# Performance work log

Hardware: AMD Instinct MI355X
Metric: run time of the kernel (lower is better)

The kernel has to match this reference:

```python
import math
import jax, jax.numpy as jnp
from jax import lax

D_MODEL = 2048
BATCH = 4
SEQ = 2048
DEPTH = 4

HEAD_DIM = 128
MEM_LEN = 256
MEM_HEADS = 4
A_HEADS = 6
A_PATTERNS = ((128, 1), (512, 4), (2048, 16))
B_HEADS = 6
MOBA_BLOCK = 256
MOBA_TOPK = 3
MOBA_QCHUNK = 32
C_HEADS = 24
C_KV_HEADS = 3
C_HEAD_DIM = 64
C_WINDOW = 128
BAND_BLOCK = 128
ROPE_THETA = 10000.0
EPS = 1e-6
NEG = -1e30

EVEN_WIDTH = (A_HEADS + B_HEADS + MEM_HEADS) * HEAD_DIM
ODD_WIDTH = C_HEADS * C_HEAD_DIM + MEM_HEADS * HEAD_DIM
EVEN_SPLITS = [A_HEADS * HEAD_DIM] * 3 + [B_HEADS * HEAD_DIM] * 3 + [MEM_HEADS * HEAD_DIM, EVEN_WIDTH]
ODD_SPLITS = [C_HEADS * C_HEAD_DIM, C_KV_HEADS * C_HEAD_DIM, C_KV_HEADS * C_HEAD_DIM, MEM_HEADS * HEAD_DIM, ODD_WIDTH]
EVEN_IN = sum(EVEN_SPLITS)
ODD_IN = sum(ODD_SPLITS)
EVEN_OFFSETS = [sum(EVEN_SPLITS[:i + 1]) for i in range(len(EVEN_SPLITS) - 1)]
ODD_OFFSETS = [sum(ODD_SPLITS[:i + 1]) for i in range(len(ODD_SPLITS) - 1)]


def rmsnorm(x, g):
    xf = x.astype(jnp.float32)
    y = xf * lax.rsqrt(jnp.mean(xf * xf, axis=-1, keepdims=True) + EPS)
    return (y * g.astype(jnp.float32)).astype(x.dtype)


def rope(x, pos):
    d = x.shape[-1]
    half = d // 2
    inv_freq = jnp.exp(jnp.arange(half, dtype=jnp.float32) * (-2.0 * math.log(ROPE_THETA) / d))
    ang = pos.astype(jnp.float32)[:, None, :, None] * inv_freq
    cos, sin = jnp.cos(ang), jnp.sin(ang)
    xf = x.astype(jnp.float32)
    x1, x2 = xf[..., :half], xf[..., half:]
    return jnp.concatenate([x1 * cos - x2 * sin, x2 * cos + x1 * sin], axis=-1).astype(x.dtype)


def split_heads(t, n):
    b, s, _ = t.shape
    return t.reshape(b, s, n, -1).transpose(0, 2, 1, 3)


def merge_heads(t):
    b, h, s, d = t.shape
    return t.transpose(0, 2, 1, 3).reshape(b, s, h * d)


def banded_attention(q, k, v, max_dist, sink=None):
    n, r, L, d = q.shape
    blk = BAND_BLOCK
    nb = -(-L // blk)
    pad = nb * blk - L
    qp = jnp.pad(q, ((0, 0), (0, 0), (0, pad), (0, 0))).reshape(n, r, nb, blk, d)
    kc = jnp.pad(k, ((0, 0), (0, pad), (0, 0))).reshape(n, nb, blk, d)
    vc = jnp.pad(v, ((0, 0), (0, pad), (0, 0))).reshape(n, nb, blk, d)
    kb = jnp.concatenate([jnp.pad(kc[:, :-1], ((0, 0), (1, 0), (0, 0), (0, 0))), kc], axis=2)
    vb = jnp.concatenate([jnp.pad(vc[:, :-1], ((0, 0), (1, 0), (0, 0), (0, 0))), vc], axis=2)
    s = jnp.einsum('nrbqd,nbkd->nrbqk', qp, kb, preferred_element_type=jnp.float32) * (d ** -0.5)
    qi = jnp.arange(blk)[:, None]
    ki = jnp.arange(2 * blk)[None, :]
    dist = qi + blk - ki
    k_abs = jnp.arange(nb)[:, None, None] * blk - blk + ki[None]
    mask = ((dist >= 0) & (dist <= max_dist))[None] & (k_abs >= 0)
    s = jnp.where(mask, s, NEG)
    lse = jax.nn.logsumexp(s, axis=-1)
    if sink is not None:
        lse = jnp.logaddexp(lse, sink[:, :, None, None])
    p = jnp.exp(s - lse[..., None])
    out = jnp.einsum('nrbqk,nbkd->nrbqd', p.astype(v.dtype), vb)
    return out.reshape(n, r, nb * blk, d)[:, :, :L], lse.reshape(n, r, nb * blk)[:, :, :L]


def dilated_mixture_attention(q, k, v):
    b, h, s, d = q.shape
    outs, lses = [], []
    for window, dil in A_PATTERNS:
        L = s // dil

        def fold(t):
            return t.reshape(b, h, L, dil, d).transpose(0, 1, 3, 2, 4).reshape(b * h * dil, L, d)

        o, l = banded_attention(fold(q)[:, None], fold(k), fold(v), window // dil)
        outs.append(o[:, 0].reshape(b, h, dil, L, d).transpose(0, 1, 3, 2, 4).reshape(b, h, s, d))
        lses.append(l[:, 0].reshape(b, h, dil, L).transpose(0, 1, 3, 2).reshape(b, h, s))
    w = jax.nn.softmax(jnp.stack(lses), axis=0)
    out = jnp.einsum('gbhs,gbhsd->bhsd', w, jnp.stack(outs).astype(jnp.float32))
    return out.astype(q.dtype)


def moba_attention(q, k, v):
    b, h, s, d = q.shape
    scale = d ** -0.5
    nblk = -(-s // MOBA_BLOCK)
    sp = nblk * MOBA_BLOCK
    kp = jnp.pad(k, ((0, 0), (0, 0), (0, sp - s), (0, 0)))
    vp = jnp.pad(v, ((0, 0), (0, 0), (0, sp - s), (0, 0)))
    kblk = kp.reshape(b, h, nblk, MOBA_BLOCK, d)
    vblk = vp.reshape(b, h, nblk, MOBA_BLOCK, d)
    kmean = jnp.mean(kblk.astype(jnp.float32), axis=3)
    gate = jnp.einsum('bhsd,bhnd->bhsn', q.astype(jnp.float32), kmean)
    own = jnp.arange(s) // MOBA_BLOCK
    past = jnp.arange(nblk)[None, :] < own[:, None]
    gate = jnp.where(past, gate, NEG)
    topk = min(MOBA_TOPK, nblk)
    _, sel = lax.top_k(gate, topk)
    sel_valid = jnp.arange(topk)[None, :] < own[:, None]
    qc = MOBA_QCHUNK
    nq = s // qc
    nsel = topk * MOBA_BLOCK
    bi = jnp.arange(b)[:, None, None]
    hi = jnp.arange(h)[None, :, None]

    def chunk(args):
        c, q_c, sel_c, valid_c = args
        flat = sel_c.reshape(b, h, qc * topk)
        k_sel = kblk[bi, hi, flat].reshape(b, h, qc, nsel, d)
        v_sel = vblk[bi, hi, flat].reshape(b, h, qc, nsel, d)
        s_sel = jnp.einsum('bhqd,bhqkd->bhqk', q_c, k_sel, preferred_element_type=jnp.float32) * scale
        s_sel = jnp.where(jnp.repeat(valid_c, MOBA_BLOCK, axis=1), s_sel, NEG)
        start = (c * qc) // MOBA_BLOCK * MOBA_BLOCK
        k_own = lax.dynamic_slice_in_dim(kp, start, MOBA_BLOCK, axis=2)
        v_own = lax.dynamic_slice_in_dim(vp, start, MOBA_BLOCK, axis=2)
        s_own = jnp.einsum('bhqd,bhkd->bhqk', q_c, k_own, preferred_element_type=jnp.float32) * scale
        qpos = c * qc + jnp.arange(qc)
        kpos = start + jnp.arange(MOBA_BLOCK)
        s_own = jnp.where(kpos[None, :] <= qpos[:, None], s_own, NEG)
        p = jax.nn.softmax(jnp.concatenate([s_sel, s_own], axis=-1), axis=-1).astype(v.dtype)
        return (jnp.einsum('bhqk,bhqkd->bhqd', p[..., :nsel], v_sel)
                + jnp.einsum('bhqk,bhkd->bhqd', p[..., nsel:], v_own))

    xs = (jnp.arange(nq),
          q.reshape(b, h, nq, qc, d).transpose(2, 0, 1, 3, 4),
          sel.reshape(b, h, nq, qc, topk).transpose(2, 0, 1, 3, 4),
          sel_valid.reshape(nq, qc, topk))
    out = lax.map(chunk, xs)
    return out.transpose(1, 2, 0, 3, 4).reshape(b, h, s, d)


def swa_sink_attention(q, k, v, sinks):
    b, hq, s, d = q.shape
    g = k.shape[1]
    r = hq // g
    sink = jnp.broadcast_to(sinks.astype(jnp.float32).reshape(1, g, r), (b, g, r)).reshape(b * g, r)
    o, _ = banded_attention(q.reshape(b * g, r, s, d), k.reshape(b * g, s, d), v.reshape(b * g, s, d),
                            C_WINDOW - 1, sink)
    return o.reshape(b, hq, s, d)


def memory_attention(q, mk, mv):
    s = jnp.einsum('bhsd,bhmd->bhsm', q, mk, preferred_element_type=jnp.float32) * (q.shape[-1] ** -0.5)
    p = jax.nn.softmax(s, axis=-1).astype(mv.dtype)
    return jnp.einsum('bhsm,bhmd->bhsd', p, mv)


def memory_kv(mem_n, w_mem_kv):
    mk, mv = jnp.split(mem_n @ w_mem_kv, 2, axis=-1)
    return split_heads(mk, MEM_HEADS), split_heads(mv, MEM_HEADS)


def even_mixer(h, pos, mem_n, w_in, w_mem_kv, w_out):
    qa, ka, va, qb, kb, vb, qm, gate = jnp.split(h @ w_in, EVEN_OFFSETS, axis=-1)
    mk, mv = memory_kv(mem_n, w_mem_kv)
    ya = dilated_mixture_attention(rope(split_heads(qa, A_HEADS), pos), rope(split_heads(ka, A_HEADS), pos),
                                   split_heads(va, A_HEADS))
    yb = moba_attention(rope(split_heads(qb, B_HEADS), pos), rope(split_heads(kb, B_HEADS), pos),
                        split_heads(vb, B_HEADS))
    ym = memory_attention(split_heads(qm, MEM_HEADS), mk, mv)
    y = jnp.concatenate([merge_heads(ya), merge_heads(yb), merge_heads(ym)], axis=-1) * jax.nn.silu(gate)
    return y @ w_out


def odd_mixer(h, pos, mem_n, w_in, w_mem_kv, w_out, sinks):
    qc, kc, vc, qm, gate = jnp.split(h @ w_in, ODD_OFFSETS, axis=-1)
    mk, mv = memory_kv(mem_n, w_mem_kv)
    yc = swa_sink_attention(rope(split_heads(qc, C_HEADS), pos), rope(split_heads(kc, C_KV_HEADS), pos),
                            split_heads(vc, C_KV_HEADS), sinks)
    ym = memory_attention(split_heads(qm, MEM_HEADS), mk, mv)
    y = jnp.concatenate([merge_heads(yc), merge_heads(ym)], axis=-1) * jax.nn.silu(gate)
    return y @ w_out


def setup_inputs(seed: int = 0) -> dict:
    key = jax.random.key(seed)
    ks = jax.random.split(key, 16)
    n_even = (DEPTH + 1) // 2
    n_odd = DEPTH // 2
    f32 = jnp.float32
    x = jax.random.normal(ks[0], (BATCH, SEQ, D_MODEL), f32)
    mem = jax.random.normal(ks[1], (BATCH, MEM_LEN, D_MODEL), f32)
    offset = jax.random.randint(ks[2], (BATCH, 1), 0, 4096, dtype=jnp.int32)
    positions = (jnp.arange(SEQ, dtype=jnp.int32)[None, :] + offset).astype(jnp.int32)
    din = D_MODEL ** -0.5
    return {
        'x': x,
        'mem': mem,
        'positions': positions,
        'even_norm': 1.0 + 0.02 * jax.random.normal(ks[3], (n_even, D_MODEL), f32),
        'even_w_in': jax.random.normal(ks[4], (n_even, D_MODEL, EVEN_IN), f32) * din,
        'even_w_mem_kv': jax.random.normal(ks[5], (n_even, D_MODEL, 2 * MEM_HEADS * HEAD_DIM), f32) * din,
        'even_w_out': jax.random.normal(ks[6], (n_even, EVEN_WIDTH, D_MODEL), f32) * EVEN_WIDTH ** -0.5,
        'odd_norm': 1.0 + 0.02 * jax.random.normal(ks[7], (n_odd, D_MODEL), f32),
        'odd_w_in': jax.random.normal(ks[8], (n_odd, D_MODEL, ODD_IN), f32) * din,
        'odd_w_mem_kv': jax.random.normal(ks[9], (n_odd, D_MODEL, 2 * MEM_HEADS * HEAD_DIM), f32) * din,
        'odd_w_out': jax.random.normal(ks[10], (n_odd, ODD_WIDTH, D_MODEL), f32) * ODD_WIDTH ** -0.5,
        'odd_sinks': 0.5 * jax.random.normal(ks[11], (n_odd, C_HEADS), f32),
        'mem_norm': 1.0 + 0.02 * jax.random.normal(ks[12], (D_MODEL,), f32),
        'final_norm': 1.0 + 0.02 * jax.random.normal(ks[13], (D_MODEL,), f32),
    }


def reference(x, mem, positions, even_norm, even_w_in, even_w_mem_kv, even_w_out,
              odd_norm, odd_w_in, odd_w_mem_kv, odd_w_out, odd_sinks, mem_norm, final_norm):
    mem_n = rmsnorm(mem, mem_norm)
    for layer in range(DEPTH):
        i = layer // 2
        if layer % 2 == 0:
            x = x + even_mixer(rmsnorm(x, even_norm[i]), positions, mem_n,
                               even_w_in[i], even_w_mem_kv[i], even_w_out[i])
        else:
            x = x + odd_mixer(rmsnorm(x, odd_norm[i]), positions, mem_n,
                              odd_w_in[i], odd_w_mem_kv[i], odd_w_out[i], odd_sinks[i])
    return rmsnorm(x, final_norm)
```

## Files before the change

kernel.hip:

```cpp
#include <hip/hip_runtime.h>
#include <cstdio>
#include <cstdint>

#ifndef AN_MASK
#define AN_MASK 63
#endif
#ifndef MK_PER_PHASE
#define MK_PER_PHASE 0
#endif

namespace {
#define LAS __attribute__((address_space(3)))
#define GAS __attribute__((address_space(1)))
typedef unsigned short bf16_t;
typedef short bf16x8 __attribute__((ext_vector_type(8)));
typedef short s16x4 __attribute__((ext_vector_type(4)));
typedef float f32x4 __attribute__((ext_vector_type(4)));
typedef float f32x16 __attribute__((ext_vector_type(16)));
typedef unsigned u32x4 __attribute__((ext_vector_type(4)));
typedef GAS unsigned gu32;
#define RLX_AGENT __ATOMIC_RELAXED, __HIP_MEMORY_SCOPE_AGENT
#define LDS_WAIT() asm volatile("s_waitcnt lgkmcnt(0)" ::: "memory")
#define VM_WAIT() asm volatile("s_waitcnt vmcnt(0)" ::: "memory")
#define SBAR() __builtin_amdgcn_sched_barrier(0)

constexpr int BATCH = 4, SEQ = 2048, DM = 2048, NTOK = BATCH * SEQ, MEML = 256, NMEM = BATCH * MEML;
constexpr int EVEN_N = 7168, ODD_N = 4480, ODD_NP = 4608;
constexpr int KDIM = 2048;
constexpr float EPS = 1e-6f;
constexpr int NWAVES = 8;

constexpr size_t MiB = 1u << 20;
constexpr size_t WS_CTL = 0, CTL_ZERO_BYTES = 1 * MiB;
constexpr size_t WS_WIN_E0 = 1 * MiB, WS_WIN_E1 = 29 * MiB, WS_WIN_O0 = 57 * MiB, WS_WIN_O1 = 75 * MiB;
constexpr size_t WS_WOUT = 93 * MiB;
constexpr size_t WS_WMKV = 125 * MiB;
constexpr size_t WS_XB = 141 * MiB;
constexpr size_t WS_QKV = 173 * MiB;
constexpr size_t WS_Y = 285 * MiB;
constexpr size_t WS_OG = 317 * MiB;
constexpr size_t WS_LSE = 353 * MiB;
constexpr size_t WS_MKV = 354 * MiB;
constexpr size_t WS_MEMN = 362 * MiB;
constexpr size_t WS_CS128 = 366 * MiB;
constexpr size_t WS_CS64 = 370 * MiB;
constexpr size_t WS_END = 372 * MiB;
constexpr int CW_BAR = 4096;
constexpr int CW_SSQ = 16384;
constexpr int CW_KM = 65536;
constexpr int CW_Q = 131072;
static_assert((CW_Q + 64 * 8) * 4 <= (int)CTL_ZERO_BYTES, "ctl");

constexpr int RING_BYTES = 131072;
constexpr int LDSCTL_OFF = RING_BYTES, MISC_OFF = LDSCTL_OFF + 320;
constexpr int LDS_BYTES = 147456;

__device__ __forceinline__ unsigned f2bf(float f) { unsigned u = __builtin_bit_cast(unsigned, f); return (u + 0x7fffu + ((u >> 16) & 1u)) >> 16; }
__device__ __forceinline__ unsigned pk2(float lo, float hi) { return f2bf(lo) | (f2bf(hi) << 16); }
__device__ __forceinline__ unsigned cvt_pk_bf16(float lo, float hi) { unsigned r; asm volatile("v_cvt_pk_bf16_f32 %0, %1, %2" : "=v"(r) : "v"(lo), "v"(hi)); return r; }
__device__ __forceinline__ float bflo(unsigned w) { return __builtin_bit_cast(float, w << 16); }
__device__ __forceinline__ float bfhi(unsigned w) { return __builtin_bit_cast(float, w & 0xffff0000u); }

constexpr int BM = 256, BK = 64, HALF = 128, HTB = HALF * BK * 2, NXCD = 8, WGM = 8;
__device__ __forceinline__ int lds_byte(int r, int c) { const int st = (r >> 4) * 2 + (c >> 5), rr = r & 15, cc = c & 31, ob = rr * 64 + cc * 2; return st * 1024 + (ob ^ (((ob >> 9) & 1) << 5)); }
__device__ __forceinline__ void stage_rc(int b, int& R, int& C) { const int st = b / 1024, sb = b % 1024, swz = sb ^ (((sb >> 9) & 1) << 5); R = (st >> 1) * 16 + swz / 64; C = (st & 1) * 32 + (swz % 64) / 2; }
__device__ __forceinline__ int perm32(int rho) { const int n = rho >> 4, i = rho & 15; return 8 * (i >> 2) + 4 * n + (i & 3); }

struct Unit { int pm, pn, s; };
enum { EM_PLAIN = 0, EM_INPROJ = 1, EM_OUTPROJ = 2 };
struct GemmP { const bf16_t* A; const bf16_t* Bt; int mode, l; unsigned char* ws; const float* xin; float* out; };
__device__ __forceinline__ void tile_of(int wgid, int nM, int nN, int& pm, int& pn) {
    const int nwg = nM * nN; { const int q = nwg / NXCD, r = nwg % NXCD, xcd = wgid % NXCD, off = wgid / NXCD; wgid = (xcd < r ? xcd * (q + 1) : r * (q + 1) + (xcd - r) * q) + off; }
    const int nig = WGM * nN, gid = wgid / nig, fm = gid * WGM, gsz = (nM - fm) < WGM ? (nM - fm) : WGM;
    pm = fm + ((wgid % nig) % gsz); pn = (wgid % nig) / gsz;
}
struct Order {
    int nwg0, nwg1, nM0, nN0, G, c;
    __device__ __forceinline__ bool next(int i, Unit& u) const {
        const int L = i * G + c; if (L >= nwg0 + nwg1) return false;
        if (L < nwg0) { u.s = 0; tile_of(L, nM0, nN0, u.pm, u.pn); } else { u.s = 1; tile_of(L - nwg0, 4, 16, u.pm, u.pn); }
        return true;
    }
};

__device__ __forceinline__ void epi_run(const GemmP& P, const f32x4 (&acc)[2][2][4][2], const Unit& u, int wr, int wc, int fr, int fq) {
    const int row0 = u.pm * BM + wr * 64 + fr;
    const int colt = u.pn * BM + wc * 32 + 8 * fq;
    const int mode = u.s ? EM_PLAIN : P.mode;
    unsigned char* ws = P.ws;
    if (mode == EM_PLAIN) {
        bf16_t* O = (bf16_t*)(ws + WS_MKV);
#pragma unroll
        for (int ai = 0; ai < 2; ++ai)
#pragma unroll
            for (int m = 0; m < 4; ++m) { bf16_t* rowp = O + (size_t)(row0 + ai * HALF + m * 16) * 4096 + colt;
#pragma unroll
                for (int bj = 0; bj < 2; ++bj) { const f32x4 v0 = acc[ai][bj][m][0], v1 = acc[ai][bj][m][1];
                    u32x4 w; w.x = cvt_pk_bf16(v0[0], v0[1]); w.y = cvt_pk_bf16(v0[2], v0[3]); w.z = cvt_pk_bf16(v1[0], v1[1]); w.w = cvt_pk_bf16(v1[2], v1[3]);
                    *(u32x4*)(rowp + bj * HALF) = w; } }
    } else if (mode == EM_INPROJ) {
        const int l = P.l, odd = l & 1, ldo = odd ? ODD_NP : EVEN_N;
        bf16_t* O = (bf16_t*)(ws + WS_QKV);
        const float* ssq = (const float*)(ws + WS_CTL) + CW_SSQ + l * NTOK;
        const float* cs128 = (const float*)(ws + WS_CS128); const float* cs64 = (const float*)(ws + WS_CS64);
        float* km = (float*)(ws + WS_CTL) + CW_KM + (size_t)(l >> 1) * (4 * 6 * 8 * 128);
        int kind; bool kmean = false;
        if (odd) { kind = (u.pn <= 6) ? 2 : (u.pn <= 9 ? 0 : 3); }
        else { kind = (u.pn < 6) ? 1 : (u.pn < 9 ? 0 : (u.pn < 15 ? 1 : (u.pn < 20 ? 0 : 3))); kmean = (u.pn >= 12 && u.pn < 15); }
        float ks[2][8];
#pragma unroll
        for (int bj = 0; bj < 2; ++bj)
#pragma unroll
            for (int e = 0; e < 8; ++e) ks[bj][e] = 0.f;
#pragma unroll
        for (int ai = 0; ai < 2; ++ai)
#pragma unroll
            for (int m = 0; m < 4; ++m) {
                const int row = row0 + ai * HALF + m * 16;
                const float rs = __builtin_amdgcn_rsqf(ssq[row] * (1.0f / DM) + EPS);
                f32x4 cs = {1.f, 1.f, 1.f, 1.f}, sn = {0.f, 0.f, 0.f, 0.f};
                if (kind == 1) { const float* t = cs128 + (size_t)row * 128 + (16 * wc + 4 * fq); cs = *(const f32x4*)t; sn = *(const f32x4*)(t + 64); }
                else if (kind == 2) { const float* t = cs64 + (size_t)row * 64 + (16 * (wc & 1) + 4 * fq); cs = *(const f32x4*)t; sn = *(const f32x4*)(t + 32); }
                bf16_t* rowp = O + (size_t)row * ldo + colt;
#pragma unroll
                for (int bj = 0; bj < 2; ++bj) {
                    f32x4 v0 = acc[ai][bj][m][0] * rs, v1 = acc[ai][bj][m][1] * rs;
                    if (kind == 1 || kind == 2) { const f32x4 o0 = v0 * cs - v1 * sn, o1 = v1 * cs + v0 * sn; v0 = o0; v1 = o1; }
                    else if (kind == 3) {
#pragma unroll
                        for (int j = 0; j < 4; ++j) { v0[j] = v0[j] * __builtin_amdgcn_rcpf(1.0f + __builtin_amdgcn_exp2f(-1.4426950408889634f * v0[j]));
                                                      v1[j] = v1[j] * __builtin_amdgcn_rcpf(1.0f + __builtin_amdgcn_exp2f(-1.4426950408889634f * v1[j])); }
                    }
                    if (kmean) {
#pragma unroll
                        for (int j = 0; j < 4; ++j) { ks[bj][j] += v0[j]; ks[bj][4 + j] += v1[j]; }
                    }
                    u32x4 w; w.x = cvt_pk_bf16(v0[0], v0[1]); w.y = cvt_pk_bf16(v0[2], v0[3]); w.z = cvt_pk_bf16(v1[0], v1[1]); w.w = cvt_pk_bf16(v1[2], v1[3]);
                    *(u32x4*)(rowp + bj * HALF) = w;
                }
            }
        if (kmean) {
#pragma unroll
            for (int bj = 0; bj < 2; ++bj)
#pragma unroll
                for (int e = 0; e < 8; ++e) { float s = ks[bj][e]; s += __shfl_xor(s, 1); s += __shfl_xor(s, 2); s += __shfl_xor(s, 4); s += __shfl_xor(s, 8); ks[bj][e] = s; }
            if (fr == 0) {
                const int b = u.pm >> 3, n = u.pm & 7;
#pragma unroll
                for (int bj = 0; bj < 2; ++bj) { const int h = (u.pn - 12) * 2 + bj; float* dst = km + ((size_t)((b * 6 + h) * 8 + n)) * 128 + wc * 32 + 8 * fq;
#pragma unroll
                    for (int e = 0; e < 8; ++e) atomicAdd(dst + e, ks[bj][e]); }
            }
        }
    } else {
        const int l = P.l;
        const float* xres = (l == 0) ? P.xin : (const float*)P.out; float* xout = P.out;
        bf16_t* xb = (bf16_t*)(ws + WS_XB); const bool wxb = (l != 3);
        float* ssq_out = (float*)(ws + WS_CTL) + CW_SSQ + (l + 1) * NTOK;
#pragma unroll
        for (int ai = 0; ai < 2; ++ai)
#pragma unroll
            for (int m = 0; m < 4; ++m) {
                const int row = row0 + ai * HALF + m * 16; float ss = 0.f;
#pragma unroll
                for (int bj = 0; bj < 2; ++bj) {
                    const size_t off = (size_t)row * DM + colt + bj * HALF;
                    const f32x4 a = *(const f32x4*)(xres + off), b = *(const f32x4*)(xres + off + 4);
                    const f32x4 v0 = acc[ai][bj][m][0] + a, v1 = acc[ai][bj][m][1] + b;
                    *(f32x4*)(xout + off) = v0; *(f32x4*)(xout + off + 4) = v1;
                    if (wxb) { u32x4 w; w.x = cvt_pk_bf16(v0[0], v0[1]); w.y = cvt_pk_bf16(v0[2], v0[3]); w.z = cvt_pk_bf16(v1[0], v1[1]); w.w = cvt_pk_bf16(v1[2], v1[3]); *(u32x4*)(xb + off) = w; }
                    ss += (v0[0] * v0[0] + v0[1] * v0[1]) + (v0[2] * v0[2] + v0[3] * v0[3]) + (v1[0] * v1[0] + v1[1] * v1[1]) + (v1[2] * v1[2] + v1[3] * v1[3]);
                }
                ss += __shfl_xor(ss, 16); ss += __shfl_xor(ss, 32);
                if (fq == 0) atomicAdd(ssq_out + row, ss);
            }
    }
}

__device__ __forceinline__ void gemm_phase(LAS unsigned char* lds, const GemmP& P, const Order& S, const int tid) {
    const int wid = __builtin_amdgcn_readfirstlane(tid >> 6), lane = tid & 63, wr = wid >> 2, wc = wid & 3, fr = lane & 15, fq = lane >> 4;
    constexpr int K = KDIM, nt = K / BK;
    unsigned voffA[2], voffB[2];
#pragma unroll
    for (int i = 0; i < 2; ++i) { int R, C; stage_rc(tid * 16 + i * 8192, R, C); const int Rb = (R & ~31) + perm32(R & 31);
        voffA[i] = (unsigned)(R * K + C) * 2u; voffB[i] = (unsigned)(Rb * K + C) * 2u; }
    constexpr size_t kstep = (size_t)(BK * 2);
    constexpr size_t hstep = (size_t)HALF * K * 2;
    constexpr size_t tstep = 2 * hstep;
    const unsigned ldsw = (unsigned)wid * 1024u;
    const int aoff = lds_byte(wr * 64 + fr, fq * 8), boff = lds_byte(wc * 32 + fr, fq * 8);
#define PG8_SA(b, h) (((b) * 2 + (h)) * HTB)
#define PG8_SB(b, h) ((4 + (b) * 2 + (h)) * HTB)
#define PG8_STAGE(bufoff, gbase, voff) do { _Pragma("unroll") for (int _i = 0; _i < 2; ++_i) \
        __builtin_amdgcn_global_load_lds((const unsigned*)((const char*)(gbase) + (voff)[_i]), (LAS unsigned*)(lds + (bufoff) + ldsw + _i * 8192), 16, 0, 0); } while (0)
#define PG8_LDA(dst, b, h) do { _Pragma("unroll") for (int m = 0; m < 4; ++m) _Pragma("unroll") for (int k = 0; k < 2; ++k) dst[m][k] = *(const LAS bf16x8*)(lds + PG8_SA(b, h) + aoff + m * 2048 + k * 1024); } while (0)
#define PG8_LDB(dst, b, h) do { _Pragma("unroll") for (int n = 0; n < 2; ++n) _Pragma("unroll") for (int k = 0; k < 2; ++k) dst[n][k] = *(const LAS bf16x8*)(lds + PG8_SB(b, h) + boff + n * 2048 + k * 1024); } while (0)
#define PG8_MMA(ai, bj, At, Bt) do { __builtin_amdgcn_s_setprio(1); _Pragma("unroll") for (int m = 0; m < 4; ++m) _Pragma("unroll") for (int n = 0; n < 2; ++n) _Pragma("unroll") for (int k = 0; k < 2; ++k) \
        acc[ai][bj][m][n] = __builtin_amdgcn_mfma_f32_16x16x32_bf16(Bt[n][k], At[m][k], acc[ai][bj][m][n], 0, 0, 0); __builtin_amdgcn_s_setprio(0); } while (0)
#define PG8_WAIT_V(n) asm volatile("s_waitcnt vmcnt(" #n ")" ::: "memory")
#define PG8_WAIT_L(n) asm volatile("s_waitcnt lgkmcnt(" #n ")" ::: "memory")
#define PG8_BAR __builtin_amdgcn_s_barrier()
#define PG8_SCHED __builtin_amdgcn_sched_barrier(0)
    Unit cur, nxt; int ui = 0;
    if (!S.next(0, cur)) return;
    f32x4 acc[2][2][4][2];
#pragma unroll
    for (int a = 0; a < 2; ++a)
#pragma unroll
// ... 316 lines not shown
            asm volatile("s_waitcnt vmcnt(0)" ::: "memory");
            const unsigned og = xb_add(&bar[XB_TOP], 1u);
            const unsigned tg = og / nx;
            if (og + 1u == (tg + 1u) * nx) xb_add(&bar[XB_TOPGEN], 1u);
            else XB_SPIN(xb_ld(&bar[XB_TOPGEN]) == tg, bar);
            __builtin_amdgcn_fence(__ATOMIC_ACQUIRE, "agent");
            xb_add(&bar[XB_XGEN(b.x)], 1u);
            asm volatile("s_waitcnt vmcnt(0)" ::: "memory");
        } else {
            XB_SPIN(xb_ld(&bar[XB_XGEN(b.x)]) == gen, bar);
            __builtin_amdgcn_fence(__ATOMIC_ACQUIRE, "agent");
            asm volatile("s_waitcnt vmcnt(0)" ::: "memory");
        }
    }
    __syncthreads();
}

__device__ __forceinline__ float wave_sum(float v) {
#pragma unroll
    for (int o = 1; o < 64; o <<= 1) v += __shfl_xor(v, o);
    return v;
}
__device__ __forceinline__ int phys_even(int n) {
    if (n >= 4608) return n;
    const int seg = n / 768; if (seg == 2 || seg == 5) return n;
    const int i = n & 127, hb = n - i, ii = i & 63, g = ii >> 2, e = (ii & 3) + ((i >> 6) << 2);
    return hb + 8 * g + e;
}
__device__ __forceinline__ int phys_odd(int n) {
    if (n < 1728) { const int i = n & 63, hb = n - i, ii = i & 31, g = ii >> 2, e = (ii & 3) + ((i >> 5) << 2); return hb + 8 * g + e; }
    if (n < 1920) return n + 64;
    return n + 128;
}
__device__ __forceinline__ void transpose_item(const float* W, int N, const float* gk, bf16_t* WT, int mapkind, int rowoff, LAS float* scr, int item, int lane) {
    const int nblk = N / 32, kb = item / nblk, nb = item % nblk, k0 = 64 * kb, n0 = 32 * nb;
#pragma unroll 8
    for (int i = 0; i < 32; ++i) { const int kk = 2 * i + (lane >> 5); float w = W[(size_t)(k0 + kk) * N + n0 + (lane & 31)]; if (gk) w *= gk[k0 + kk]; scr[kk * 33 + (lane & 31)] = w; }
    LDS_WAIT(); asm volatile("" ::: "memory");
    const int c = lane & 7;
#pragma unroll
    for (int j = 0; j < 4; ++j) { const int n = (lane >> 3) + 8 * j; const LAS float* s = scr + (8 * c) * 33 + n;
        const int nl = n0 + n; const int p = (mapkind == 1 ? phys_even(nl) : (mapkind == 2 ? phys_odd(nl) : nl)) + rowoff;
        u32x4 o; o.x = pk2(s[0 * 33], s[1 * 33]); o.y = pk2(s[2 * 33], s[3 * 33]); o.z = pk2(s[4 * 33], s[5 * 33]); o.w = pk2(s[6 * 33], s[7 * 33]);
        *(u32x4*)(WT + (size_t)p * KDIM + k0 + 8 * c) = o; }
    LDS_WAIT(); asm volatile("" ::: "memory");
}

struct Args {
    const float* x; const float* mem; const int* pos;
    const float* even_norm; const float* even_w_in; const float* even_w_mkv; const float* even_w_out;
    const float* odd_norm; const float* odd_w_in; const float* odd_w_mkv; const float* odd_w_out; const float* odd_sinks;
    const float* mem_norm; const float* final_norm;
    float* out; unsigned char* ws;
    int ph_lo, ph_hi;
};
constexpr int N_PHASES = 18;

__device__ __forceinline__ bool decode_main(int idx, int l, int wave, AU& u) {
    const int odd = l & 1;
    u.koff1 = 32; u.kstep = 64; u.moba_n = -1; u.band = 1 << 28; u.causal = 1; u.kvsel = 0; u.kd1 = 0; u.pair = 0; u.whalf = 0; u.kmoff = 0;
    if (!odd) {
        if (idx < 192) {
            const int n = 7 - idx / 24, bh = idx % 24, b = bh / 6, h = bh % 6; const int tb = b * SEQ * EVEN_N;
            u.qoff = tb + 2304 + h * 128; u.qs = EVEN_N; u.koff = tb + 3072 + h * 128; u.voff = tb + 3840 + h * 128; u.ks = EVEN_N;
            u.L = SEQ; u.qrow_w = 256 * n + 32 * wave; u.kt0 = 0; u.nsteps = 4 * (n + 1); u.moba_n = n;
            u.kmoff = (l >> 1) * (4 * 6 * 8 * 128) + ((b * 6 + h) * 8) * 128;
        } else if (idx < 576) {
            const int i = idx - 192, pat = i / 192, j = i % 192, bh = j % 24, rr = j / 24, b = bh / 6, h = bh % 6;
            const int dil = pat ? 4 : 1, res = pat ? (rr & 3) : 0, kblk = pat ? (rr >> 2) : rr;
            const int tb = (b * SEQ + res) * EVEN_N;
            u.qoff = tb + h * 128; u.qs = dil * EVEN_N; u.koff = tb + 768 + h * 128; u.voff = tb + 1536 + h * 128; u.ks = dil * EVEN_N;
            u.L = SEQ / dil; u.qrow_w = 256 * kblk + 32 * wave; u.kt0 = (256 * kblk - 128) < 0 ? 0 : (256 * kblk - 128); u.nsteps = (256 * kblk + 256 - u.kt0) / 64; u.band = 128;
        } else if (idx < 704) {
            const int i = idx - 576, b = i / 32, hm = (i / 8) % 4, blk = i % 8;
            u.qoff = b * SEQ * EVEN_N + 4608 + hm * 128; u.qs = EVEN_N;
            u.kvsel = 1; u.koff = b * MEML * 4096 + l * 1024 + hm * 128; u.voff = u.koff + 512; u.ks = 4096;
            u.L = MEML; u.qrow_w = 256 * blk + 32 * wave; u.kt0 = 0; u.nsteps = 4; u.causal = 0;
        } else {
// ... 36 lines not shown
        if (idx < 128) { const int i = idx, b = i / 32, hm = (i / 8) % 4;
            e.epi = 1; e.ooff = b * SEQ * DM + 1536 + hm * 128; e.os = DM; e.goff = b * SEQ * ODD_NP + 2560 + 1536 + hm * 128; e.gs = ODD_NP;
        } else { const int i = idx - 128, b = i / 192, g = (i / 64) % 3, hq = 8 * g + wave;
            e.epi = 1; e.ooff = b * SEQ * DM + hq * 64; e.os = DM; e.goff = b * SEQ * ODD_NP + 2560 + hq * 64; e.gs = ODD_NP;
            e.has_sink = 1; e.sink = sinks[(l >> 1) * 24 + hq];
        }
    }
}

}

typedef __attribute__((address_space(4))) const Args* KArgs;
#define LAUNDER_S(p) asm volatile("" : "+s"(p))

__global__ void __launch_bounds__(NWAVES * 64, 2) fwd_kernel(Args args_unused) {
    extern __shared__ __attribute__((aligned(16))) unsigned char lds_raw[];
    LAS unsigned char* lds = (LAS unsigned char*)lds_raw;
    volatile LAS unsigned* MISC = (volatile LAS unsigned*)(lds + MISC_OFF);
    const int tid0 = threadIdx.x;
    const int G = gridDim.x; const int bx = blockIdx.x; const int vcu = (G % 8 == 0) ? (bx % 8) * (G / 8) + bx / 8 : bx;
    const KArgs ka0 = (KArgs)__builtin_amdgcn_kernarg_segment_ptr();
    for (int i = tid0; i < (LDS_BYTES - LDSCTL_OFF) / 4; i += NWAVES * 64) ((LAS unsigned*)(lds + LDSCTL_OFF))[i] = 0u;
    __syncthreads();
    XcdBarrier bar; { unsigned char* ws0 = ka0->ws; bar.bar = (unsigned*)(ws0 + WS_CTL) + CW_BAR; bar.x = 0; bar.st = nullptr;
        if (!MK_PER_PHASE) bar = xcd_barrier_post((unsigned*)(ws0 + WS_CTL) + CW_BAR, MISC + 8); }
    const int ph_lo = ka0->ph_lo, ph_hi = ka0->ph_hi;

    for (int ph = ph_lo; ph < ph_hi; ++ph) {
        int tid = tid0; asm volatile("" : "+v"(tid));
        const int lane = tid & 63, wave = __builtin_amdgcn_readfirstlane(tid >> 6);
        KArgs ka = ka0; LAUNDER_S(ka);
        unsigned char* ws = ka->ws;
        if (ph == 0 && (AN_MASK & 1)) {
            LAS float* scr = (LAS float*)(lds + wave * 16384);
            const int gw = vcu * NWAVES + wave, NGW = G * NWAVES;
            constexpr int I_E = 32 * (EVEN_N / 32), I_O = 32 * (ODD_N / 32), I_W = 32 * (DM / 32), I_M = 32 * (1024 / 32);
            constexpr int NITEMS = 2 * I_E + 2 * I_O + 4 * I_W + 4 * I_M;
            for (int it = gw; it < NITEMS; it += NGW) {
                int r = it;
                if (r < 2 * I_E) { const int i = r / I_E; r -= i * I_E; transpose_item(ka->even_w_in + (size_t)i * DM * EVEN_N, EVEN_N, ka->even_norm + i * DM, (bf16_t*)(ws + (i ? WS_WIN_E1 : WS_WIN_E0)), 1, 0, scr, r, lane); continue; } r -= 2 * I_E;
                if (r < 2 * I_O) { const int i = r / I_O; r -= i * I_O; transpose_item(ka->odd_w_in + (size_t)i * DM * ODD_N, ODD_N, ka->odd_norm + i * DM, (bf16_t*)(ws + (i ? WS_WIN_O1 : WS_WIN_O0)), 2, 0, scr, r, lane); continue; } r -= 2 * I_O;
                if (r < 4 * I_W) { const int l = r / I_W; r -= l * I_W; const float* W = ((l & 1) ? ka->odd_w_out : ka->even_w_out) + (size_t)(l >> 1) * DM * DM;
                    transpose_item(W, DM, nullptr, (bf16_t*)(ws + WS_WOUT + (size_t)l * 8 * MiB), 0, 0, scr, r, lane); continue; } r -= 4 * I_W;
                { const int l = r / I_M; r -= l * I_M; const float* W = ((l & 1) ? ka->odd_w_mkv : ka->even_w_mkv) + (size_t)(l >> 1) * DM * 1024;
                    transpose_item(W, 1024, nullptr, (bf16_t*)(ws + WS_WMKV), 0, l * 1024, scr, r, lane); }
            }
            bf16_t* XB = (bf16_t*)(ws + WS_XB); bf16_t* MEMN = (bf16_t*)(ws + WS_MEMN); float* SSQ = (float*)(ws + WS_CTL) + CW_SSQ;
            const float* xin = ka->x; const float* memin = ka->mem; const float* mnorm = ka->mem_norm;
            for (int m = gw; m < NTOK + NMEM; m += NGW) {
                const bool isx = m < NTOK; const int row = isx ? m : m - NTOK;
                const f32x4* xr = (const f32x4*)((isx ? xin : memin) + (size_t)row * DM) + lane;
                f32x4 v[8]; float s = 0.f;
#pragma unroll
                for (int j = 0; j < 8; ++j) { v[j] = xr[64 * j]; s += (v[j].x * v[j].x + v[j].y * v[j].y) + (v[j].z * v[j].z + v[j].w * v[j].w); }
                s = wave_sum(s);
                unsigned long long* o8 = (unsigned long long*)((isx ? XB : MEMN) + (size_t)row * DM) + lane;
                if (isx) {
                    if (lane == 0) SSQ[row] = s;
#pragma unroll
                    for (int j = 0; j < 8; ++j) o8[64 * j] = (unsigned long long)pk2(v[j].x, v[j].y) | ((unsigned long long)pk2(v[j].z, v[j].w) << 32);
                } else {
                    const float rs = 1.0f / sqrtf(s * (1.0f / DM) + EPS);
                    const f32x4* gr = (const f32x4*)mnorm + lane;
#pragma unroll
                    for (int j = 0; j < 8; ++j) { const f32x4 g = gr[64 * j]; o8[64 * j] = (unsigned long long)pk2(v[j].x * rs * g.x, v[j].y * rs * g.y) | ((unsigned long long)pk2(v[j].z * rs * g.z, v[j].w * rs * g.w) << 32); }
                }
            }
            float* CS128 = (float*)(ws + WS_CS128); float* CS64 = (float*)(ws + WS_CS64); const int* posp = ka->pos;
            for (int tk = gw; tk < NTOK; tk += NGW) {
                const float pf = (float)posp[tk];
                { const float inv = expf((float)lane * (float)(-2.0 * 9.210340371976184 / 128.0)); const float ang = pf * inv;
                  const double rev = (double)ang * 0.15915494309189535; const float fr = (float)(rev - rint(rev));
                  CS128[(size_t)tk * 128 + lane] = __builtin_amdgcn_cosf(fr); CS128[(size_t)tk * 128 + 64 + lane] = __builtin_amdgcn_sinf(fr); }
                if (lane < 32) { const float inv = expf((float)lane * (float)(-2.0 * 9.210340371976184 / 64.0)); const float ang = pf * inv;
                  const double rev = (double)ang * 0.15915494309189535; const float fr = (float)(rev - rint(rev));
                  CS64[(size_t)tk * 64 + lane] = __builtin_amdgcn_cosf(fr); CS64[(size_t)tk * 64 + 32 + lane] = __builtin_amdgcn_sinf(fr); }
            }
        } else if (ph == 17 && (AN_MASK & 2)) {
            const int gw = vcu * NWAVES + wave, NGW = G * NWAVES;
            const float* ssq = (const float*)(ws + WS_CTL) + CW_SSQ + 4 * NTOK; float* outp = ka->out; const float* fnorm = ka->final_norm;
            for (int m = gw; m < NTOK; m += NGW) {
                const float rs = 1.0f / sqrtf(ssq[m] * (1.0f / DM) + EPS);
                f32x4* xr = (f32x4*)(outp + (size_t)m * DM) + lane; const f32x4* gr = (const f32x4*)fnorm + lane;
#pragma unroll
                for (int j = 0; j < 8; ++j) { f32x4 v = xr[64 * j]; const f32x4 g = gr[64 * j]; v = v * rs * g; xr[64 * j] = v; }
            }
        } else if (ph >= 1 && ph <= 16) {
            const int l = (ph - 1) >> 2, sub = (ph - 1) & 3, odd = l & 1, li = l >> 1;
            if ((sub == 0 && (AN_MASK & 4)) || (sub == 3 && (AN_MASK & 8))) {
                GemmP P; P.ws = ws; P.l = l; P.xin = ka->x; P.out = ka->out;
                Order S; S.G = G; S.c = bx; S.nM0 = NTOK / 256;
                if (sub == 0) { P.mode = EM_INPROJ; P.A = (const bf16_t*)(ws + WS_XB); P.Bt = (const bf16_t*)(ws + (odd ? (li ? WS_WIN_O1 : WS_WIN_O0) : (li ? WS_WIN_E1 : WS_WIN_E0)));
                    S.nN0 = (odd ? ODD_NP : EVEN_N) / 256; S.nwg1 = (l == 0) ? 64 : 0; }
                else { P.mode = EM_OUTPROJ; P.A = (const bf16_t*)(ws + WS_Y); P.Bt = (const bf16_t*)(ws + WS_WOUT + (size_t)l * 8 * MiB); S.nN0 = DM / 256; S.nwg1 = 0; }
                S.nwg0 = S.nM0 * S.nN0;
                gemm_phase(lds, P, S, tid);
            } else if (sub == 2 && (AN_MASK & 16)) {
                if (!odd) {
                    const float* LSE = (const float*)(ws + WS_LSE); const bf16_t* OG = (const bf16_t*)(ws + WS_OG); const bf16_t* QKV = (const bf16_t*)(ws + WS_QKV); bf16_t* Y = (bf16_t*)(ws + WS_Y);
                    const long NIT = (long)NTOK * 96;
                    for (long it = (long)bx * 512 + tid; it < NIT; it += (long)G * 512) {
                        const int tok = (int)(it / 96), c = (int)(it % 96), h = c >> 4;
                        const float l0 = LSE[(size_t)tok * 6 + h], l1 = LSE[(size_t)NTOK * 6 + (size_t)tok * 6 + h], l2 = LSE[(size_t)2 * NTOK * 6 + (size_t)tok * 6 + h];
                        const float mx = fmaxf(l0, fmaxf(l1, l2));
                        float w0 = __expf(l0 - mx), w1 = __expf(l1 - mx), w2 = __expf(l2 - mx); const float inv = 1.0f / (w0 + w1 + w2); w0 *= inv; w1 *= inv; w2 *= inv;
                        const u32x4 a = *(const u32x4*)(OG + (size_t)tok * 768 + c * 8), b = *(const u32x4*)(OG + (size_t)NTOK * 768 + (size_t)tok * 768 + c * 8), cc = *(const u32x4*)(OG + (size_t)2 * NTOK * 768 + (size_t)tok * 768 + c * 8);
                        const u32x4 g = *(const u32x4*)(QKV + (size_t)tok * EVEN_N + 5120 + c * 8);
                        u32x4 o;
#define CMB(f) cvt_pk_bf16((w0 * bflo(a.f) + w1 * bflo(b.f) + w2 * bflo(cc.f)) * bflo(g.f), (w0 * bfhi(a.f) + w1 * bfhi(b.f) + w2 * bfhi(cc.f)) * bfhi(g.f))
                        o.x = CMB(x); o.y = CMB(y); o.z = CMB(z); o.w = CMB(w);
#undef CMB
                        *(u32x4*)(Y + (size_t)tok * DM + c * 8) = o;
                    }
                }
            } else if (sub == 1 && (AN_MASK & 32)) {
                gu32* qctr = (gu32*)(ws + WS_CTL) + CW_Q + 64 * l;
                constexpr int NUNITS = 896;
                int it = 0;
                if (tid == 0) MISC[16] = __hip_atomic_fetch_add(qctr, 1u, RLX_AGENT);
                __syncthreads();
                int idx = (int)MISC[16];
                while (idx < NUNITS) {
                    if (tid == 0) MISC[16 + ((it + 1) & 1)] = __hip_atomic_fetch_add(qctr, 1u, RLX_AGENT);
// ... 7 lines not shown
                    __syncthreads();
                    idx = (int)MISC[16 + ((it + 1) & 1)]; ++it;
                }
            }
        }
        if (ph + 1 < ph_hi) { if (!(ph >= 1 && ph <= 16 && ((ph - 1) & 3) == 2 && (((ph - 1) >> 2) & 1))) xcd_barrier(bar); }
    }
}

extern "C" void kernel_launch(void* const* d_in, const int* in_sizes, int n_in, void* d_out, int out_size, void* d_ws, size_t ws_size, hipStream_t stream) {
    static int grid = 0;
    if (grid == 0) {
        if (n_in != 14 || in_sizes[0] != NTOK * DM || out_size != NTOK * DM || ws_size < WS_END) { fprintf(stderr, "kernel_launch: unexpected shapes (n_in %d, in0 %d, out %d, ws %zu)\n", n_in, n_in > 0 ? in_sizes[0] : -1, out_size, ws_size); grid = -1; return; }
        int dev = 0, cus = 0, per_cu = 0;
        if (hipGetDevice(&dev) != hipSuccess || hipDeviceGetAttribute(&cus, hipDeviceAttributeMultiprocessorCount, dev) != hipSuccess) { grid = -1; return; }
        if (hipFuncSetAttribute((const void*)fwd_kernel, hipFuncAttributeMaxDynamicSharedMemorySize, LDS_BYTES) != hipSuccess) { fprintf(stderr, "kernel_launch: hipFuncSetAttribute failed\n"); grid = -1; return; }
        if (hipOccupancyMaxActiveBlocksPerMultiprocessor(&per_cu, (const void*)fwd_kernel, NWAVES * 64, LDS_BYTES) != hipSuccess || per_cu < 1) { fprintf(stderr, "kernel_launch: occupancy query says %d blocks/CU\n", per_cu); }
        (void)hipGetLastError();
        grid = cus;
    }
    if (grid < 0) return;
    (void)hipMemsetAsync((char*)d_ws + WS_CTL, 0, CTL_ZERO_BYTES, stream);
    Args a{};
    a.x = (const float*)d_in[0]; a.mem = (const float*)d_in[1]; a.pos = (const int*)d_in[2];
    a.even_norm = (const float*)d_in[3]; a.even_w_in = (const float*)d_in[4]; a.even_w_mkv = (const float*)d_in[5]; a.even_w_out = (const float*)d_in[6];
    a.odd_norm = (const float*)d_in[7]; a.odd_w_in = (const float*)d_in[8]; a.odd_w_mkv = (const float*)d_in[9]; a.odd_w_out = (const float*)d_in[10]; a.odd_sinks = (const float*)d_in[11];
    a.mem_norm = (const float*)d_in[12]; a.final_norm = (const float*)d_in[13];
    a.out = (float*)d_out; a.ws = (unsigned char*)d_ws;
#if MK_PER_PHASE
    for (int ph = 0; ph < N_PHASES; ++ph) { a.ph_lo = ph; a.ph_hi = ph + 1; hipLaunchKernelGGL(fwd_kernel, dim3(grid), dim3(NWAVES * 64), LDS_BYTES, stream, a); }
#else
    a.ph_lo = 0; a.ph_hi = N_PHASES;
    hipLaunchKernelGGL(fwd_kernel, dim3(grid), dim3(NWAVES * 64), LDS_BYTES, stream, a);
#endif
    const hipError_t le = hipPeekAtLastError();
    if (le != hipSuccess) fprintf(stderr, "kernel_launch: launch failed: %s\n", hipGetErrorName(le));
}
```

Before: 1.833 ms.

## Replace SSQ atomics with per-column-tile partials and drop LDS transpose in weight conversion

The out-projection epilogue no longer does an atomicAdd per row into a shared sum-of-squares array. Each column tile now reduces its partial through LDS and writes it to a separate slot in a new 8-way partial buffer, which consumers sum at read time. Weight conversion to bf16 drops the LDS-staged transpose: each lane loads 64 strided floats of one column into registers and writes packed rows directly. This removes atomic contention and LDS round-trips, but adds more loads at the consumers and heavy register use, and adds an optional probe-launch path.

```diff
diff --git a/kernel.hip b/kernel.hip
--- a/kernel.hip
+++ b/kernel.hip
@@ -44,7 +44,8 @@
 constexpr size_t WS_MEMN = 362 * MiB;
 constexpr size_t WS_CS128 = 366 * MiB;
 constexpr size_t WS_CS64 = 370 * MiB;
-constexpr size_t WS_END = 372 * MiB;
+constexpr size_t WS_SSQ = 372 * MiB;
+constexpr size_t WS_END = 374 * MiB;
 constexpr int CW_BAR = 4096;
 constexpr int CW_SSQ = 16384;
 constexpr int CW_KM = 65536;
@@ -54,6 +55,7 @@
 constexpr int RING_BYTES = 131072;
 constexpr int LDSCTL_OFF = RING_BYTES, MISC_OFF = LDSCTL_OFF + 320;
 constexpr int LDS_BYTES = 147456;
+constexpr int XTBL_OFF = LDSCTL_OFF + 1024;
 
 __device__ __forceinline__ unsigned f2bf(float f) { unsigned u = __builtin_bit_cast(unsigned, f); return (u + 0x7fffu + ((u >> 16) & 1u)) >> 16; }
 __device__ __forceinline__ unsigned pk2(float lo, float hi) { return f2bf(lo) | (f2bf(hi) << 16); }
@@ -68,7 +70,7 @@
 
 struct Unit { int pm, pn, s; };
 enum { EM_PLAIN = 0, EM_INPROJ = 1, EM_OUTPROJ = 2 };
-struct GemmP { const bf16_t* A; const bf16_t* Bt; int mode, l; unsigned char* ws; const float* xin; float* out; };
+struct GemmP { const bf16_t* A; const bf16_t* Bt; int mode, l; unsigned char* ws; const float* xin; float* out; LAS unsigned char* lds; };
 __device__ __forceinline__ void tile_of(int wgid, int nM, int nN, int& pm, int& pn) {
     const int nwg = nM * nN; { const int q = nwg / NXCD, r = nwg % NXCD, xcd = wgid % NXCD, off = wgid / NXCD; wgid = (xcd < r ? xcd * (q + 1) : r * (q + 1) + (xcd - r) * q) + off; }
     const int nig = WGM * nN, gid = wgid / nig, fm = gid * WGM, gsz = (nM - fm) < WGM ? (nM - fm) : WGM;
@@ -101,7 +103,7 @@
     } else if (mode == EM_INPROJ) {
         const int l = P.l, odd = l & 1, ldo = odd ? ODD_NP : EVEN_N;
         bf16_t* O = (bf16_t*)(ws + WS_QKV);
-        const float* ssq = (const float*)(ws + WS_CTL) + CW_SSQ + l * NTOK;
+        const float* ssq = (const float*)(ws + WS_SSQ) + (size_t)l * 8 * NTOK;
         const float* cs128 = (const float*)(ws + WS_CS128); const float* cs64 = (const float*)(ws + WS_CS64);
         float* km = (float*)(ws + WS_CTL) + CW_KM + (size_t)(l >> 1) * (4 * 6 * 8 * 128);
         int kind; bool kmean = false;
@@ -117,7 +119,10 @@
 #pragma unroll
             for (int m = 0; m < 4; ++m) {
                 const int row = row0 + ai * HALF + m * 16;
-                const float rs = __builtin_amdgcn_rsqf(ssq[row] * (1.0f / DM) + EPS);
+                float sq = 0.f;
+#pragma unroll
+                for (int j = 0; j < 8; ++j) sq += ssq[(size_t)j * NTOK + row];
+                const float rs = __builtin_amdgcn_rsqf(sq * (1.0f / DM) + EPS);
                 f32x4 cs = {1.f, 1.f, 1.f, 1.f}, sn = {0.f, 0.f, 0.f, 0.f};
                 if (kind == 1) { const float* t = cs128 + (size_t)row * 128 + (16 * wc + 4 * fq); cs = *(const f32x4*)t; sn = *(const f32x4*)(t + 64); }
                 else if (kind == 2) { const float* t = cs64 + (size_t)row * 64 + (16 * (wc & 1) + 4 * fq); cs = *(const f32x4*)t; sn = *(const f32x4*)(t + 32); }
@@ -156,7 +161,8 @@
         const int l = P.l;
         const float* xres = (l == 0) ? P.xin : (const float*)P.out; float* xout = P.out;
         bf16_t* xb = (bf16_t*)(ws + WS_XB); const bool wxb = (l != 3);
-        float* ssq_out = (float*)(ws + WS_CTL) + CW_SSQ + (l + 1) * NTOK;
+        float* ssq_out = (float*)(ws + WS_SSQ) + (size_t)(l + 1) * 8 * NTOK + (size_t)u.pn * NTOK + u.pm * BM;
+        LAS float* xt = (LAS float*)(P.lds + XTBL_OFF);
 #pragma unroll
         for (int ai = 0; ai < 2; ++ai)
 #pragma unroll
@@ -172,8 +178,11 @@
                     ss += (v0[0] * v0[0] + v0[1] * v0[1]) + (v0[2] * v0[2] + v0[3] * v0[3]) + (v1[0] * v1[0] + v1[1] * v1[1]) + (v1[2] * v1[2] + v1[3] * v1[3]);
                 }
                 ss += __shfl_xor(ss, 16); ss += __shfl_xor(ss, 32);
-                if (fq == 0) atomicAdd(ssq_out + row, ss);
-            }
+                if (fq == 0) xt[(ai * HALF + wr * 64 + m * 16 + fr) * 4 + wc] = ss;
+            }
+        LDS_WAIT(); __builtin_amdgcn_s_barrier(); asm volatile("" ::: "memory");
+        { const int lane = fq * 16 + fr, wid = wr * 4 + wc, r = wid * 32 + (lane & 31);
+          if (lane < 32) { const f32x4 t = *(const LAS f32x4*)(xt + r * 4); ssq_out[r] = (t[0] + t[1]) + (t[2] + t[3]); } }
     }
 }
 
@@ -556,18 +565,21 @@
     if (n < 1920) return n + 64;
     return n + 128;
 }
-__device__ __forceinline__ void transpose_item(const float* W, int N, const float* gk, bf16_t* WT, int mapkind, int rowoff, LAS float* scr, int item, int lane) {
-    const int nblk = N / 32, kb = item / nblk, nb = item % nblk, k0 = 64 * kb, n0 = 32 * nb;
-#pragma unroll 8
-    for (int i = 0; i < 32; ++i) { const int kk = 2 * i + (lane >> 5); float w = W[(size_t)(k0 + kk) * N + n0 + (lane & 31)]; if (gk) w *= gk[k0 + kk]; scr[kk * 33 + (lane & 31)] = w; }
-    LDS_WAIT(); asm volatile("" ::: "memory");
-    const int c = lane & 7;
-#pragma unroll
-    for (int j = 0; j < 4; ++j) { const int n = (lane >> 3) + 8 * j; const LAS float* s = scr + (8 * c) * 33 + n;
-        const int nl = n0 + n; const int p = (mapkind == 1 ? phys_even(nl) : (mapkind == 2 ? phys_odd(nl) : nl)) + rowoff;
-        u32x4 o; o.x = pk2(s[0 * 33], s[1 * 33]); o.y = pk2(s[2 * 33], s[3 * 33]); o.z = pk2(s[4 * 33], s[5 * 33]); o.w = pk2(s[6 * 33], s[7 * 33]);
-        *(u32x4*)(WT + (size_t)p * KDIM + k0 + 8 * c) = o; }
-    LDS_WAIT(); asm volatile("" ::: "memory");
+__device__ __forceinline__ void convert_item(const float* W, int N, const float* gk, bf16_t* WT, int mapkind, int rowoff, int item, int lane) {
+    const int nblk = N / 64, kb = item / nblk, nb = item % nblk, k0 = 64 * kb, n = 64 * nb + lane;
+    const int p = (mapkind == 1 ? phys_even(n) : (mapkind == 2 ? phys_odd(n) : n)) + rowoff;
+    const float* src = W + (size_t)k0 * N + n;
+    bf16_t* dst = WT + (size_t)p * KDIM + k0;
+    float v[64];
+#pragma unroll
+    for (int j = 0; j < 64; ++j) v[j] = src[(size_t)j * N];
+    if (gk) {
+#pragma unroll
+        for (int j = 0; j < 64; ++j) v[j] *= gk[k0 + j];
+    }
+#pragma unroll
+    for (int kk = 0; kk < 8; ++kk) { u32x4 o; o.x = pk2(v[8 * kk], v[8 * kk + 1]); o.y = pk2(v[8 * kk + 2], v[8 * kk + 3]); o.z = pk2(v[8 * kk + 4], v[8 * kk + 5]); o.w = pk2(v[8 * kk + 6], v[8 * kk + 7]);
+        *(u32x4*)(dst + 8 * kk) = o; }
 }
 
 struct Args {
@@ -670,20 +682,19 @@
         KArgs ka = ka0; LAUNDER_S(ka);
         unsigned char* ws = ka->ws;
         if (ph == 0 && (AN_MASK & 1)) {
-            LAS float* scr = (LAS float*)(lds + wave * 16384);
             const int gw = vcu * NWAVES + wave, NGW = G * NWAVES;
-            constexpr int I_E = 32 * (EVEN_N / 32), I_O = 32 * (ODD_N / 32), I_W = 32 * (DM / 32), I_M = 32 * (1024 / 32);
+            constexpr int I_E = 32 * (EVEN_N / 64), I_O = 32 * (ODD_N / 64), I_W = 32 * (DM / 64), I_M = 32 * (1024 / 64);
             constexpr int NITEMS = 2 * I_E + 2 * I_O + 4 * I_W + 4 * I_M;
             for (int it = gw; it < NITEMS; it += NGW) {
                 int r = it;
-                if (r < 2 * I_E) { const int i = r / I_E; r -= i * I_E; transpose_item(ka->even_w_in + (size_t)i * DM * EVEN_N, EVEN_N, ka->even_norm + i * DM, (bf16_t*)(ws + (i ? WS_WIN_E1 : WS_WIN_E0)), 1, 0, scr, r, lane); continue; } r -= 2 * I_E;
-                if (r < 2 * I_O) { const int i = r / I_O; r -= i * I_O; transpose_item(ka->odd_w_in + (size_t)i * DM * ODD_N, ODD_N, ka->odd_norm + i * DM, (bf16_t*)(ws + (i ? WS_WIN_O1 : WS_WIN_O0)), 2, 0, scr, r, lane); continue; } r -= 2 * I_O;
+                if (r < 2 * I_E) { const int i = r / I_E; r -= i * I_E; convert_item(ka->even_w_in + (size_t)i * DM * EVEN_N, EVEN_N, ka->even_norm + i * DM, (bf16_t*)(ws + (i ? WS_WIN_E1 : WS_WIN_E0)), 1, 0, r, lane); continue; } r -= 2 * I_E;
+                if (r < 2 * I_O) { const int i = r / I_O; r -= i * I_O; convert_item(ka->odd_w_in + (size_t)i * DM * ODD_N, ODD_N, ka->odd_norm + i * DM, (bf16_t*)(ws + (i ? WS_WIN_O1 : WS_WIN_O0)), 2, 0, r, lane); continue; } r -= 2 * I_O;
                 if (r < 4 * I_W) { const int l = r / I_W; r -= l * I_W; const float* W = ((l & 1) ? ka->odd_w_out : ka->even_w_out) + (size_t)(l >> 1) * DM * DM;
-                    transpose_item(W, DM, nullptr, (bf16_t*)(ws + WS_WOUT + (size_t)l * 8 * MiB), 0, 0, scr, r, lane); continue; } r -= 4 * I_W;
+                    convert_item(W, DM, nullptr, (bf16_t*)(ws + WS_WOUT + (size_t)l * 8 * MiB), 0, 0, r, lane); continue; } r -= 4 * I_W;
                 { const int l = r / I_M; r -= l * I_M; const float* W = ((l & 1) ? ka->odd_w_mkv : ka->even_w_mkv) + (size_t)(l >> 1) * DM * 1024;
-                    transpose_item(W, 1024, nullptr, (bf16_t*)(ws + WS_WMKV), 0, l * 1024, scr, r, lane); }
-            }
-            bf16_t* XB = (bf16_t*)(ws + WS_XB); bf16_t* MEMN = (bf16_t*)(ws + WS_MEMN); float* SSQ = (float*)(ws + WS_CTL) + CW_SSQ;
+                    convert_item(W, 1024, nullptr, (bf16_t*)(ws + WS_WMKV), 0, l * 1024, r, lane); }
+            }
+            bf16_t* XB = (bf16_t*)(ws + WS_XB); bf16_t* MEMN = (bf16_t*)(ws + WS_MEMN); float* SSQ = (float*)(ws + WS_SSQ);
             const float* xin = ka->x; const float* memin = ka->mem; const float* mnorm = ka->mem_norm;
             for (int m = gw; m < NTOK + NMEM; m += NGW) {
                 const bool isx = m < NTOK; const int row = isx ? m : m - NTOK;
@@ -694,7 +705,7 @@
                 s = wave_sum(s);
                 unsigned long long* o8 = (unsigned long long*)((isx ? XB : MEMN) + (size_t)row * DM) + lane;
                 if (isx) {
-                    if (lane == 0) SSQ[row] = s;
+                    if (lane < 8) SSQ[(size_t)lane * NTOK + row] = lane == 0 ? s : 0.f;
 #pragma unroll
                     for (int j = 0; j < 8; ++j) o8[64 * j] = (unsigned long long)pk2(v[j].x, v[j].y) | ((unsigned long long)pk2(v[j].z, v[j].w) << 32);
                 } else {
@@ -716,9 +727,12 @@
             }
         } else if (ph == 17 && (AN_MASK & 2)) {
             const int gw = vcu * NWAVES + wave, NGW = G * NWAVES;
-            const float* ssq = (const float*)(ws + WS_CTL) + CW_SSQ + 4 * NTOK; float* outp = ka->out; const float* fnorm = ka->final_norm;
+            const float* ssq = (const float*)(ws + WS_SSQ) + (size_t)4 * 8 * NTOK; float* outp = ka->out; const float* fnorm = ka->final_norm;
             for (int m = gw; m < NTOK; m += NGW) {
-                const float rs = 1.0f / sqrtf(ssq[m] * (1.0f / DM) + EPS);
+                float sq = 0.f;
+#pragma unroll
+                for (int j = 0; j < 8; ++j) sq += ssq[(size_t)j * NTOK + m];
+                const float rs = 1.0f / sqrtf(sq * (1.0f / DM) + EPS);
                 f32x4* xr = (f32x4*)(outp + (size_t)m * DM) + lane; const f32x4* gr = (const f32x4*)fnorm + lane;
 #pragma unroll
                 for (int j = 0; j < 8; ++j) { f32x4 v = xr[64 * j]; const f32x4 g = gr[64 * j]; v = v * rs * g; xr[64 * j] = v; }
@@ -726,7 +740,7 @@
         } else if (ph >= 1 && ph <= 16) {
             const int l = (ph - 1) >> 2, sub = (ph - 1) & 3, odd = l & 1, li = l >> 1;
             if ((sub == 0 && (AN_MASK & 4)) || (sub == 3 && (AN_MASK & 8))) {
-                GemmP P; P.ws = ws; P.l = l; P.xin = ka->x; P.out = ka->out;
+                GemmP P; P.ws = ws; P.l = l; P.xin = ka->x; P.out = ka->out; P.lds = lds;
                 Order S; S.G = G; S.c = bx; S.nM0 = NTOK / 256;
                 if (sub == 0) { P.mode = EM_INPROJ; P.A = (const bf16_t*)(ws + WS_XB); P.Bt = (const bf16_t*)(ws + (odd ? (li ? WS_WIN_O1 : WS_WIN_O0) : (li ? WS_WIN_E1 : WS_WIN_E0)));
                     S.nN0 = (odd ? ODD_NP : EVEN_N) / 256; S.nwg1 = (l == 0) ? 64 : 0; }
@@ -800,6 +814,13 @@
 #else
     a.ph_lo = 0; a.ph_hi = N_PHASES;
     hipLaunchKernelGGL(fwd_kernel, dim3(grid), dim3(NWAVES * 64), LDS_BYTES, stream, a);
+#ifdef PROBE_PHASES
+    {
+        const int pp[] = PROBE_PHASES;
+        (void)hipMemsetAsync((char*)d_ws + WS_CTL + (size_t)CW_Q * 4, 0, 64 * 8 * 4, stream);
+        for (unsigned i = 0; i < sizeof(pp) / sizeof(pp[0]); ++i) { a.ph_lo = pp[i]; a.ph_hi = pp[i] + 1; hipLaunchKernelGGL(fwd_kernel, dim3(grid), dim3(NWAVES * 64), LDS_BYTES, stream, a); }
+    }
+#endif
 #endif
     const hipError_t le = hipPeekAtLastError();
     if (le != hipSuccess) fprintf(stderr, "kernel_launch: launch failed: %s\n", hipGetErrorName(le));
```

New measurement: 1.700 ms. 7.2% less time.
